# Kernel optimization log

Measured on AMD Instinct MI355X. Metric: run time of the kernel, lower is better.

The kernel has to match this reference:

```python
"""Two-layer interleaved hybrid decoder trunk (Jamba / Qwen3-Next-style interleaving).

Layer i uses token mixer (i mod 2): layer 0 = gated linear attention (GLA, chunked),
layer 1 = multi-head latent attention (DeepSeek-V3-style MLA with low-rank q/kv and a
decoupled rotary key). Each mixer branch is widened Mamba-block style: its single combined
input projection also emits a SiLU gate path of the branch width that multiplies the branch
output before the single output projection. Sandwich RMSNorm around every sub-layer
(Gemma-2 style); the post-norm output is added to the residual.

Inputs:  x (BATCH, SEQ, D_MODEL) float32, positions (BATCH, SEQ) int32, per-layer weights.
Output:  (BATCH, SEQ, D_MODEL).
"""
import jax, jax.numpy as jnp
from jax import lax

D_MODEL = 2048
BATCH = 1
SEQ = 8192
DEPTH = 2

N_MIXERS = 2
NORM_EPS = 1e-6

GLA_HEADS = 4
GLA_QK = D_MODEL // 2
GLA_V = D_MODEL
GLA_DK = GLA_QK // GLA_HEADS
GLA_DV = GLA_V // GLA_HEADS
GLA_GATE_RANK = 16
GLA_GATE_TAU = 16.0
GLA_CHUNK = 64
GLA_IN = 2 * GLA_QK + 2 * GLA_V + GLA_GATE_RANK

MLA_HEADS = 16
MLA_Q_RANK = 512
MLA_KV_RANK = 512
MLA_NOPE = 128
MLA_ROPE = 64
MLA_V = 128
MLA_WIDTH = MLA_HEADS * MLA_V
MLA_IN = MLA_Q_RANK + MLA_KV_RANK + MLA_ROPE + MLA_WIDTH
ROPE_THETA = 10000.0
Q_BLOCK = 128


def rms_norm(x, g, eps=NORM_EPS):
    xf = x.astype(jnp.float32)
    y = xf * lax.rsqrt(jnp.mean(xf * xf, axis=-1, keepdims=True) + eps)
    return (y * g.astype(jnp.float32)).astype(x.dtype)


def _to_chunks(t, n_chunks):
    B, S, H, D = t.shape
    return t.reshape(B, n_chunks, S // n_chunks, H, D).transpose(0, 3, 1, 2, 4)


def gla_mixer(h, w_in, w_gk2, b_gk, g_onorm, w_out):
    B, S, _ = h.shape
    nC = S // GLA_CHUNK
    proj = h @ w_in
    q, k, v, gate, gk_low = jnp.split(
        proj, [GLA_QK, 2 * GLA_QK, 2 * GLA_QK + GLA_V, 2 * GLA_QK + 2 * GLA_V], axis=-1)
    gk = gk_low @ w_gk2 + b_gk
    log_a = jax.nn.log_sigmoid(gk.astype(jnp.float32)) / GLA_GATE_TAU

    q = _to_chunks(q.reshape(B, S, GLA_HEADS, GLA_DK), nC) * (GLA_DK ** -0.5)
    k = _to_chunks(k.reshape(B, S, GLA_HEADS, GLA_DK), nC)
    v = _to_chunks(v.reshape(B, S, GLA_HEADS, GLA_DV), nC)
    log_a = _to_chunks(log_a.reshape(B, S, GLA_HEADS, GLA_DK), nC)

    b = jnp.cumsum(log_a, axis=3)
    b_last = b[..., -1:, :]
    q_e = q * jnp.exp(b)
    k_e = k * jnp.exp(-b)
    k_last = k * jnp.exp(b_last - b)

    A = jnp.einsum('bhncd,bhnsd->bhncs', q_e, k_e)
    causal = jnp.tril(jnp.ones((GLA_CHUNK, GLA_CHUNK), dtype=bool))
    A = jnp.where(causal, A, 0.0)
    o_intra = jnp.einsum('bhncs,bhnsv->bhncv', A, v.astype(A.dtype))

    def step(state, xs):
        q_c, kl_c, v_c, dl_c = xs
        o_c = jnp.einsum('bhcd,bhdv->bhcv', q_c, state)
        state = state * dl_c[..., :, None] + jnp.einsum('bhcd,bhcv->bhdv', kl_c, v_c)
        return state, o_c

    state0 = jnp.zeros((B, GLA_HEADS, GLA_DK, GLA_DV), dtype=jnp.float32)
    xs = (jnp.moveaxis(q_e, 2, 0).astype(jnp.float32),
          jnp.moveaxis(k_last, 2, 0).astype(jnp.float32),
          jnp.moveaxis(v, 2, 0).astype(jnp.float32),
          jnp.moveaxis(jnp.exp(b_last[..., 0, :]), 2, 0).astype(jnp.float32))
    _, o_inter = lax.scan(step, state0, xs)
    o = o_intra + jnp.moveaxis(o_inter, 0, 2)

    o = o.transpose(0, 2, 3, 1, 4).reshape(B, S, GLA_HEADS, GLA_DV).astype(h.dtype)
    o = rms_norm(o, g_onorm).reshape(B, S, GLA_V)
    return (o * jax.nn.silu(gate)) @ w_out


def _rope(t, cos, sin):
    half = t.shape[-1] // 2
    t1, t2 = t[..., :half], t[..., half:]
    return jnp.concatenate([t1 * cos - t2 * sin, t2 * cos + t1 * sin], axis=-1)


def mla_mixer(h, positions, w_in, g_qa, w_qb, g_kva, w_kvb, w_out):
    B, S, _ = h.shape
    proj = h @ w_in
    c_q, c_kv, k_rope, gate = jnp.split(
        proj, [MLA_Q_RANK, MLA_Q_RANK + MLA_KV_RANK, MLA_Q_RANK + MLA_KV_RANK + MLA_ROPE], axis=-1)
    q = (rms_norm(c_q, g_qa) @ w_qb).reshape(B, S, MLA_HEADS, MLA_NOPE + MLA_ROPE)
    kv = (rms_norm(c_kv, g_kva) @ w_kvb).reshape(B, S, MLA_HEADS, MLA_NOPE + MLA_V)
    q_nope, q_rope = q[..., :MLA_NOPE], q[..., MLA_NOPE:]
    k_nope, v = kv[..., :MLA_NOPE], kv[..., MLA_NOPE:]

    inv_freq = ROPE_THETA ** (-jnp.arange(0, MLA_ROPE, 2, dtype=jnp.float32) / MLA_ROPE)
    ang = positions.astype(jnp.float32)[..., None] * inv_freq
    cos, sin = jnp.cos(ang), jnp.sin(ang)
    q_rope = _rope(q_rope, cos[:, :, None, :], sin[:, :, None, :]).astype(h.dtype)
    k_rope = _rope(k_rope, cos, sin).astype(h.dtype)
    q = jnp.concatenate([q_nope, q_rope], axis=-1)
    k = jnp.concatenate(
        [k_nope, jnp.broadcast_to(k_rope[:, :, None, :], (B, S, MLA_HEADS, MLA_ROPE))], axis=-1)
    scale = (MLA_NOPE + MLA_ROPE) ** -0.5

    n_blocks = S // Q_BLOCK
    q_blocks = q.reshape(B, n_blocks, Q_BLOCK, MLA_HEADS, -1).transpose(1, 0, 2, 3, 4)
    starts = jnp.arange(n_blocks, dtype=jnp.int32) * Q_BLOCK
    k_idx = jnp.arange(S, dtype=jnp.int32)

    def attend(args):
        qb, start = args
        s = jnp.einsum('bqhd,bkhd->bhqk', qb, k).astype(jnp.float32) * scale
        q_idx = start + jnp.arange(Q_BLOCK, dtype=jnp.int32)
        s = jnp.where(k_idx[None, :] <= q_idx[:, None], s, jnp.finfo(jnp.float32).min)
        p = jax.nn.softmax(s, axis=-1).astype(v.dtype)
        return jnp.einsum('bhqk,bkhv->bqhv', p, v)

    o = lax.map(attend, (q_blocks, starts))
    o = o.transpose(1, 0, 2, 3, 4).reshape(B, S, MLA_WIDTH)
    return (o * jax.nn.silu(gate)) @ w_out


def setup_inputs(seed: int = 0) -> dict:
    key = jax.random.key(seed)
    ks = jax.random.split(key, 16)

    def w(k, shape):
        return jax.random.normal(k, shape, jnp.float32) * (shape[0] ** -0.5)

    def gain(k, n):
        return 1.0 + 0.05 * jax.random.normal(k, (n,), jnp.float32)

    x = jax.random.normal(ks[0], (BATCH, SEQ, D_MODEL), jnp.float32)
    positions = jnp.broadcast_to(jnp.arange(SEQ, dtype=jnp.int32)[None, :], (BATCH, SEQ))
    return {
        "x": x,
        "positions": positions,
        "l0_pre_norm": gain(ks[1], D_MODEL),
        "l0_gla_w_in": w(ks[2], (D_MODEL, GLA_IN)),
        "l0_gla_w_gk2": w(ks[3], (GLA_GATE_RANK, GLA_QK)),
        "l0_gla_b_gk": 0.1 * jax.random.normal(ks[4], (GLA_QK,), jnp.float32),
        "l0_gla_g_onorm": gain(ks[5], GLA_DV),
        "l0_gla_w_out": w(ks[6], (GLA_V, D_MODEL)),
        "l0_post_norm": gain(ks[7], D_MODEL),
        "l1_pre_norm": gain(ks[8], D_MODEL),
        "l1_mla_w_in": w(ks[9], (D_MODEL, MLA_IN)),
        "l1_mla_g_qa": gain(ks[10], MLA_Q_RANK),
        "l1_mla_w_qb": w(ks[11], (MLA_Q_RANK, MLA_HEADS * (MLA_NOPE + MLA_ROPE))),
        "l1_mla_g_kva": gain(ks[12], MLA_KV_RANK),
        "l1_mla_w_kvb": w(ks[13], (MLA_KV_RANK, MLA_HEADS * (MLA_NOPE + MLA_V))),
        "l1_mla_w_out": w(ks[14], (MLA_WIDTH, D_MODEL)),
        "l1_post_norm": gain(ks[15], D_MODEL),
    }


def reference(x, positions,
              l0_pre_norm, l0_gla_w_in, l0_gla_w_gk2, l0_gla_b_gk, l0_gla_g_onorm, l0_gla_w_out,
              l0_post_norm,
              l1_pre_norm, l1_mla_w_in, l1_mla_g_qa, l1_mla_w_qb, l1_mla_g_kva, l1_mla_w_kvb,
              l1_mla_w_out, l1_post_norm):
    layers = [
        (l0_pre_norm, (l0_gla_w_in, l0_gla_w_gk2, l0_gla_b_gk, l0_gla_g_onorm, l0_gla_w_out),
         l0_post_norm),
        (l1_pre_norm, (l1_mla_w_in, l1_mla_g_qa, l1_mla_w_qb, l1_mla_g_kva, l1_mla_w_kvb,
                       l1_mla_w_out), l1_post_norm),
    ]
    for i in range(DEPTH):
        g_pre, params, g_post = layers[i]
        h = rms_norm(x, g_pre)
        if i % N_MIXERS == 0:
            y = gla_mixer(h, *params)
        else:
            y = mla_mixer(h, positions, *params)
        x = x + rms_norm(y, g_post)
    return x
```

## Files before the change

kernel.hip:

```cpp
#include <hip/hip_runtime.h>
#include <hip/hip_cooperative_groups.h>
#include <stdint.h>
#include <math.h>
#include <stdio.h>
namespace cg = cooperative_groups;

#ifndef MEGA
#define MEGA 1
#endif

typedef __attribute__((ext_vector_type(8))) short bf16x8;
typedef __attribute__((ext_vector_type(4))) short s16x4;
typedef __attribute__((ext_vector_type(16))) float f32x16;
typedef unsigned short bf16_t;
#define DI __device__ __forceinline__
#define MFMA32(a, b, c) __builtin_amdgcn_mfma_f32_32x32x16_bf16((a), (b), (c), 0, 0, 0)

constexpr int S_ = 8192;
constexpr size_t MiB = (size_t)1 << 20;
constexpr size_t OFF_WIN0T = 0;
constexpr size_t OFF_WOUT0T = 25 * MiB;
constexpr size_t OFF_WIN1T = 33 * MiB;
constexpr size_t OFF_WQBT = 46 * MiB;
constexpr size_t OFF_WKVBT = 49 * MiB;
// ... 179 lines not shown
  X##b0 = *(const uint4*)(bg + (ko_)); X##b1 = *(const uint4*)(bg + (size_t)64 * ldb + (ko_));
#define L_STORE(X, base_)                                                                                \
  *(uint4*)((base_) + lds_w) = X##a0; *(uint4*)((base_) + lds_w + 4096) = X##a1;                         \
  *(uint4*)((base_) + lds_w + 8192) = X##a2; *(uint4*)((base_) + lds_w + 12288) = X##a3;                 \
  *(uint4*)((base_) + 16384 + lds_w) = X##b0; *(uint4*)((base_) + 16384 + lds_w + 4096) = X##b1;         \
  if (SUMSQ) { q0 += sq8(X##a0); q1 += sq8(X##a1); q2 += sq8(X##a2); q3 += sq8(X##a3); }
#define G_READ(F, base_, c_)                                                                             \
  F##0 = *(const bf16x8*)((base_) + a_off + (c_)); F##1 = *(const bf16x8*)((base_) + a_off + 32 * 64 + (c_));              \
  F##2 = *(const bf16x8*)((base_) + a_off + 64 * 64 + (c_)); F##3 = *(const bf16x8*)((base_) + a_off + 96 * 64 + (c_));    \
  F##4 = *(const bf16x8*)((base_) + b_off + (c_)); F##5 = *(const bf16x8*)((base_) + b_off + 32 * 64 + (c_));
#define G_MMA(a0, a1, a2, a3, b0, b1)                                                                    \
    if (SWAP) {                                                                                          \
      acc[0][0] = MFMA32(b0, a0, acc[0][0]); acc[0][1] = MFMA32(b1, a0, acc[0][1]);                      \
      acc[1][0] = MFMA32(b0, a1, acc[1][0]); acc[1][1] = MFMA32(b1, a1, acc[1][1]);                      \
      acc[2][0] = MFMA32(b0, a2, acc[2][0]); acc[2][1] = MFMA32(b1, a2, acc[2][1]);                      \
      acc[3][0] = MFMA32(b0, a3, acc[3][0]); acc[3][1] = MFMA32(b1, a3, acc[3][1]);                      \
    } else {                                                                                             \
      acc[0][0] = MFMA32(a0, b0, acc[0][0]); acc[0][1] = MFMA32(a0, b1, acc[0][1]);                      \
      acc[1][0] = MFMA32(a1, b0, acc[1][0]); acc[1][1] = MFMA32(a1, b1, acc[1][1]);                      \
      acc[2][0] = MFMA32(a2, b0, acc[2][0]); acc[2][1] = MFMA32(a2, b1, acc[2][1]);                      \
      acc[3][0] = MFMA32(a3, b0, acc[3][0]); acc[3][1] = MFMA32(a3, b1, acc[3][1]);                      \
    }
#define G_MMA6(F) G_MMA(F##0, F##1, F##2, F##3, F##4, F##5)
  float q0 = 0.f, q1 = 0.f, q2 = 0.f, q3 = 0.f;
  const int sw = (r >> 2) & 3;
  const int a_off = (wm * 128 + r) * 64, b_off = 16384 + (wn * 64 + r) * 64;
  const int c0 = (h ^ sw) << 4, c1 = ((2 + h) ^ sw) << 4;
  const int nk = K >> 5;
  G_LOAD(p, 0)
  L_STORE(p, smem)
  G_LOAD(p, 32)
  __syncthreads();
  G_READ(fa, smem, c0)
  G_READ(fb, smem, c1)
  G_MMA6(fa)
  asm volatile("" ::: "memory");
  __builtin_amdgcn_sched_barrier(0);
  L_STORE(p, smem + 24576)
  {
    const int kn = ((2 < nk) ? 2 : (nk - 1)) * 32;
    G_LOAD(p, kn)
  }
  __syncthreads();
  for (int kt = 0; kt < nk - 1; kt++) {
    const char* nb = smem + ((kt + 1) & 1) * 24576;
    G_READ(fa, nb, c0)
    G_MMA6(fb)
    G_READ(fb, nb, c1)
    G_MMA6(fa)
    __builtin_amdgcn_sched_group_barrier(0x100, 6, 0);
    __builtin_amdgcn_sched_group_barrier(0x008, 8, 0);
    __builtin_amdgcn_sched_group_barrier(0x100, 6, 0);
    __builtin_amdgcn_sched_group_barrier(0x008, 8, 0);
    asm volatile("" ::: "memory");
    __builtin_amdgcn_sched_barrier(0);
    if (kt + 2 < nk) {
      L_STORE(p, smem + (kt & 1) * 24576)
    }
    {
      const int kn = ((kt + 3 < nk) ? (kt + 3) : (nk - 1)) * 32;
      G_LOAD(p, kn)
    }
    __syncthreads();
  }
  G_MMA6(fb)
#undef G_LOAD
#undef L_STORE
#undef G_READ
#undef G_MMA
#undef G_MMA6
  if (SUMSQ) {
    q0 += __shfl_xor(q0, 1); q1 += __shfl_xor(q1, 1); q2 += __shfl_xor(q2, 1); q3 += __shfl_xor(q3, 1);
    q0 += __shfl_xor(q0, 2); q1 += __shfl_xor(q1, 2); q2 += __shfl_xor(q2, 2); q3 += __shfl_xor(q3, 2);
    if (kc == 0) {
      float* rf = (float*)(smem + 49152);
      const float ik = 1.f / (float)K;
      rf[lrow] = rsqrtf(q0 * ik + 1e-6f); rf[lrow + 64] = rsqrtf(q1 * ik + 1e-6f);
      rf[lrow + 128] = rsqrtf(q2 * ik + 1e-6f); rf[lrow + 192] = rsqrtf(q3 * ik + 1e-6f);
    }
    __syncthreads();
  }
}

#define EPI_LOOP_BEGIN                                                                                           \
  {                                                                                                              \
    const int lane_ = TID & 63, w_ = TID >> 6, wm_ = w_ >> 1, wn_ = w_ & 1, r_ = lane_ & 31, h_ = lane_ >> 5; \
    _Pragma("unroll") for (int mt = 0; mt < 4; mt++) _Pragma("unroll") for (int nt = 0; nt < 2; nt++)          \
        _Pragma("unroll") for (int i = 0; i < 16; i++) {                                                         \
      const float v = acc[mt][nt][i];
#define EPI_COORD_NS const int row = m0 + wm_ * 128 + mt * 32 + crow(i, h_); const int col = n0 + wn_ * 64 + nt * 32 + r_;
#define EPI_COORD_SW const int row = m0 + wm_ * 128 + mt * 32 + r_; const int col = n0 + wn_ * 64 + nt * 32 + crow(i, h_);
#define EPI_LOOP_END }}

DI void phase_gemm_in0(const Params& p, char* smem, int bid, int nblk) {
  char* ws = opaque_ptr(p.ws);
  const bf16_t* A = (const bf16_t*)(ws + OFF_H);
  const bf16_t* B = (const bf16_t*)(ws + OFF_WIN0T);
  bf16_t* QK = (bf16_t*)(ws + OFF_QK0);
  bf16_t* V0T = (bf16_t*)(ws + OFF_V0T);
  bf16_t* G0 = (bf16_t*)(ws + OFF_G0);
  float* GKL = (float*)(ws + OFF_GKLOW);
  for (int tile = bid; tile < 32 * 48; tile += nblk) {
    const int mi = tile & 31, ni = tile >> 5;
    const int m0 = mi * 256, n0 = ni * 128;
    f32x16 acc[4][2];
    if (ni >= 16) {
      if (ni < 32) {
        gemm_main<true>(acc, A, 2048, B, 2048, 2048, m0, n0, smem);
        EPI_LOOP_BEGIN EPI_COORD_SW
          V0T[(size_t)(col - 2048) * S_ + row] = (bf16_t)f2bf(v);
        EPI_LOOP_END
      } else {
        gemm_main<false>(acc, A, 2048, B, 2048, 2048, m0, n0, smem);
        EPI_LOOP_BEGIN EPI_COORD_NS
          G0[(size_t)row * 2048 + (col - 4096)] = (bf16_t)f2bf(silu(v));
        EPI_LOOP_END
      }
    } else {
      gemm_main<false>(acc, A, 2048, B, 2048, 2048, m0, n0, smem);
      EPI_LOOP_BEGIN EPI_COORD_NS
        QK[(size_t)row * 2048 + col] = (bf16_t)f2bf(v);
      EPI_LOOP_END
    }
  }
  {
    typedef __attribute__((ext_vector_type(4))) float f32x4_t;
    const int t = TID, lane = t & 63, w = t >> 6, l15 = lane & 15, quad = lane >> 4;
    float* red = (float*)smem;
    for (int item = bid; item < 512; item += nblk) {
      const bf16_t* ap = A + (size_t)(item * 16 + l15) * 2048 + 512 * w + 8 * quad;
      const bf16_t* bp = B + (size_t)(6144 + l15) * 2048 + 512 * w + 8 * quad;
      f32x4_t c = {0.f, 0.f, 0.f, 0.f};
#pragma unroll
      for (int s = 0; s < 16; s++) {
        const bf16x8 a = *(const bf16x8*)(ap + 32 * s);
        const bf16x8 b = *(const bf16x8*)(bp + 32 * s);
        c = __builtin_amdgcn_mfma_f32_16x16x32_bf16(a, b, c, 0, 0, 0);
      }
      __syncthreads();
#pragma unroll
      for (int j = 0; j < 4; j++) red[(w * 16 + quad * 4 + j) * 16 + l15] = c[j];
      __syncthreads();
      const float v = red[t] + red[256 + t] + red[512 + t] + red[768 + t];
      GKL[(size_t)item * 256 + t] = v;
    }
  }
}

DI void phase_gla_prep(const Params& p, char* smem, int bid, int nblk) {
  char* ws = opaque_ptr(p.ws);
  const int t = TID, lane = t & 63, w = t >> 6, r = lane & 31, h = lane >> 5;
  const bf16_t* QK = (const bf16_t*)(ws + OFF_QK0);
  const float* GKL = (const float*)(ws + OFF_GKLOW);
  bf16_t* QE = (bf16_t*)(ws + OFF_QE);
  bf16_t* KLT = (bf16_t*)(ws + OFF_KLT);
  bf16_t* AM = (bf16_t*)(ws + OFF_AM);
  float* DEC = (float*)(ws + OFF_DECAY);
  if (bid == 0 && t == 0) { ((int*)(ws + OFF_CTR))[0] = 0; ((int*)(ws + OFF_CTR))[1] = 0; }
  char* lq = smem;
  char* lk = smem + 32768;
  for (int tile = bid; tile < 512; tile += nblk) {
    const int n = tile >> 2, head = tile & 3, t0 = n * 64, d = t, col = head * 256 + d;
    float w2[16];
#pragma unroll
    for (int j = 0; j < 16; j++) w2[j] = p.w_gk2[j * 1024 + col];
    const float bias = p.b_gk[col];
    float b = 0.f;
    const int dperm = (d & ~15) | ((d & 3) | ((d & 4) << 1) | ((d & 8) >> 1));
    for (int c8 = 0; c8 < 8; c8++) {
      float bj[8], qv[8], kv[8];
#pragma unroll
      for (int j = 0; j < 8; j++) {
        const int c = c8 * 8 + j;
        const float4* gl = (const float4*)(GKL + (size_t)(t0 + c) * 16);
        float4 g0 = gl[0], g1 = gl[1], g2 = gl[2], g3 = gl[3];
        float gk = bias + g0.x * w2[0] + g0.y * w2[1] + g0.z * w2[2] + g0.w * w2[3] + g1.x * w2[4] + g1.y * w2[5] + g1.z * w2[6] + g1.w * w2[7]
                 + g2.x * w2[8] + g2.y * w2[9] + g2.z * w2[10] + g2.w * w2[11] + g3.x * w2[12] + g3.y * w2[13] + g3.z * w2[14] + g3.w * w2[15];
        float la = (fminf(gk, 0.f) - __logf(1.f + __expf(-fabsf(gk)))) * (1.f / 16.f);
        b += la;
        bj[j] = b;
        qv[j] = bf2f(QK[(size_t)(t0 + c) * 2048 + col]);
        kv[j] = bf2f(QK[(size_t)(t0 + c) * 2048 + 1024 + col]);
      }
      unsigned klp[4];
#pragma unroll
      for (int j = 0; j < 8; j++) {
        const int c = c8 * 8 + j;
        const float qe = qv[j] * 0.0625f * __expf(bj[j]);
        const float ke = kv[j] * __expf(-bj[j]);
        const unsigned qeb = f2bf(qe), keb = f2bf(ke), klb = keb;
        const int lo = c * 512 + ((((d >> 3) ^ (c & 15))) << 4) + (d & 7) * 2;
        *(unsigned short*)(lq + lo) = (unsigned short)qeb;
        *(unsigned short*)(lk + lo) = (unsigned short)keb;
        QE[(size_t)(t0 + c) * 1024 + head * 256 + dperm] = (bf16_t)qeb;
        if (j & 1) klp[j >> 1] |= klb << 16; else klp[j >> 1] = klb;
      }
      uint4 o; o.x = klp[0]; o.y = klp[1]; o.z = klp[2]; o.w = klp[3];
      *(uint4*)(KLT + (size_t)(head * 256 + d) * S_ + t0 + c8 * 8) = o;
    }
    DEC[(size_t)(n * 4 + head) * 256 + d] = __expf(b);
    __syncthreads();
    {
// ... 164 lines not shown
        for (int g = 0; g < 4; g++) {
          const float4 dv = *(const float4*)(ldec + (n & 1) * 256 + 64 * w + 32 * dt + 8 * g + 4 * h);
          St[dt][4 * g + 0] *= dv.x; St[dt][4 * g + 1] *= dv.y;
          St[dt][4 * g + 2] *= dv.z; St[dt][4 * g + 3] *= dv.w;
        }
      }
      if (more) {
        const int tn = (n + 1) * 64;
#pragma unroll
        for (int s = 0; s < 4; s++) vf[s] = *(const bf16x8*)(v_p + tn + 16 * s);
#pragma unroll
        for (int dt = 0; dt < 2; dt++) {
#pragma unroll
          for (int s = 0; s < 4; s++) kl[dt][s] = *(const bf16x8*)(kl_p + (size_t)dt * 32 * S_ + tn + 16 * s);
        }
      }
      ldec[((n + 1) & 1) * 256 + t] = decn;
#pragma unroll
      for (int ct = 0; ct < 2; ct++)
#pragma unroll
        for (int i = 0; i < 16; i++) lo[(w * 64 + ct * 32 + crow(i, h)) * 32 + r] = o[ct][i];
      __syncthreads();
      {
        const int c = t >> 2, vg = (t & 3) * 8;
        float4 s0 = *(const float4*)(lo + c * 32 + vg), s1 = *(const float4*)(lo + c * 32 + vg + 4);
#pragma unroll
        for (int ww = 1; ww < 4; ww++) {
          float4 x0 = *(const float4*)(lo + (ww * 64 + c) * 32 + vg), x1 = *(const float4*)(lo + (ww * 64 + c) * 32 + vg + 4);
          s0.x += x0.x; s0.y += x0.y; s0.z += x0.z; s0.w += x0.w; s1.x += x1.x; s1.y += x1.y; s1.z += x1.z; s1.w += x1.w;
        }
        uint4 ov; ov.x = pack2(s0.x, s0.y); ov.y = pack2(s0.z, s0.w); ov.z = pack2(s1.x, s1.y); ov.w = pack2(s1.z, s1.w);
        *(uint4*)(o_p + (size_t)n * 64 * 2048) = ov;
      }
      __syncthreads();
    }
  }
}

DI void phase_og(const Params& p, char* smem, int bid, int nblk) {
  char* ws = opaque_ptr(p.ws);
  const int t = TID, lane = t & 63, w = t >> 6;
  const bf16_t* O0 = (const bf16_t*)(ws + OFF_QK0);
  const bf16_t* G0 = (const bf16_t*)(ws + OFF_G0);
  bf16_t* OG = (bf16_t*)(ws + OFF_H);
  const float4* gp = (const float4*)(p.g_onorm + lane * 8);
  const float4 ga = gp[0], gb = gp[1];
  for (int token = bid; token < S_; token += 4 * nblk) {
    uint4 ov[4], gv[4];
#pragma unroll
    for (int u = 0; u < 4; u++) {
      const int tk = token + u * nblk;
      const size_t off = (size_t)(tk < S_ ? tk : token) * 2048 + w * 512 + lane * 8;
      ov[u] = ld_nt((const uint4*)(O0 + off));
      gv[u] = ld_nt((const uint4*)(G0 + off));
    }
#pragma unroll
    for (int u = 0; u < 4; u++) {
      const int tk = token + u * nblk;
      const size_t off = (size_t)tk * 2048 + w * 512 + lane * 8;
      const float f0 = bflo(ov[u].x), f1 = bfhi(ov[u].x), f2 = bflo(ov[u].y), f3 = bfhi(ov[u].y);
      const float f4 = bflo(ov[u].z), f5 = bfhi(ov[u].z), f6 = bflo(ov[u].w), f7 = bfhi(ov[u].w);
      float ss = f0 * f0 + f1 * f1 + f2 * f2 + f3 * f3 + f4 * f4 + f5 * f5 + f6 * f6 + f7 * f7;
      ss = wave_sum(ss);
      const float rinv = rsqrtf(ss * (1.f / 512.f) + 1e-6f);
      uint4 o;
      o.x = pack2(f0 * rinv * ga.x * bflo(gv[u].x), f1 * rinv * ga.y * bfhi(gv[u].x));
      o.y = pack2(f2 * rinv * ga.z * bflo(gv[u].y), f3 * rinv * ga.w * bfhi(gv[u].y));
      o.z = pack2(f4 * rinv * gb.x * bflo(gv[u].z), f5 * rinv * gb.y * bfhi(gv[u].z));
      o.w = pack2(f6 * rinv * gb.z * bflo(gv[u].w), f7 * rinv * gb.w * bfhi(gv[u].w));
      if (tk < S_) *(uint4*)(OG + off) = o;
    }
  }
}

DI void phase_gemm_out(const Params& p, char* smem, int bid, int nblk, size_t off_w) {
  char* ws = opaque_ptr(p.ws);
  const bf16_t* A = (const bf16_t*)(ws + OFF_H);
  const bf16_t* B = (const bf16_t*)(ws + off_w);
  bf16_t* Y = (bf16_t*)(ws + OFF_Y);
  for (int tile = bid; tile < 32 * 16; tile += nblk) {
    const int mi = tile & 31, ni = tile >> 5;
    const int m0 = mi * 256, n0 = ni * 128;
    f32x16 acc[4][2];
    gemm_main<false>(acc, A, 2048, B, 2048, 2048, m0, n0, smem);
    EPI_LOOP_BEGIN EPI_COORD_NS
      Y[(size_t)row * 2048 + col] = (bf16_t)f2bf(v);
    EPI_LOOP_END
  }
}

DI void phase_post0(const Params& p, char* smem, int bid, int nblk) {
  char* ws = opaque_ptr(p.ws);
  const int t = TID, lane = t & 63, w = t >> 6;
  const bf16_t* Y = (const bf16_t*)(ws + OFF_Y);
  const float4* gpo = (const float4*)p.l0_post + lane;
  const float4* gpr = (const float4*)p.l1_pre + lane;
  for (int row = bid * 4 + w; row < S_; row += nblk * 4) {
    const uint2* yr = (const uint2*)(Y + (size_t)row * 2048) + lane;
    const float4* xr = (const float4*)(p.x + (size_t)row * 2048) + lane;
    float4 yv[8], xv[8];
#pragma unroll
    for (int j = 0; j < 8; j++) { const uint2 u = ld_nt(yr + j * 64); yv[j].x = bflo(u.x); yv[j].y = bfhi(u.x); yv[j].z = bflo(u.y); yv[j].w = bfhi(u.y); xv[j] = ld_nt(xr + j * 64); }
    float ss = 0.f;
#pragma unroll
    for (int j = 0; j < 8; j++) ss += yv[j].x * yv[j].x + yv[j].y * yv[j].y + yv[j].z * yv[j].z + yv[j].w * yv[j].w;
    ss = wave_sum(ss);
    const float rinv = rsqrtf(ss * (1.f / 2048.f) + 1e-6f);
    float4* outr = (float4*)(p.out + (size_t)row * 2048) + lane;
    float s2 = 0.f;
#pragma unroll
    for (int j = 0; j < 8; j++) {
      const float4 g = gpo[j * 64];
      xv[j].x += yv[j].x * rinv * g.x; xv[j].y += yv[j].y * rinv * g.y; xv[j].z += yv[j].z * rinv * g.z; xv[j].w += yv[j].w * rinv * g.w;
      outr[j * 64] = xv[j];
      s2 += xv[j].x * xv[j].x + xv[j].y * xv[j].y + xv[j].z * xv[j].z + xv[j].w * xv[j].w;
    }
    s2 = wave_sum(s2);
    const float r2 = rsqrtf(s2 * (1.f / 2048.f) + 1e-6f);
    uint2* hr = (uint2*)(ws + OFF_H + (size_t)row * 4096) + lane;
#pragma unroll
    for (int j = 0; j < 8; j++) {
      const float4 g = gpr[j * 64];
      uint2 o; o.x = pack2(xv[j].x * r2 * g.x, xv[j].y * r2 * g.y); o.y = pack2(xv[j].z * r2 * g.z, xv[j].w * r2 * g.w);
      hr[j * 64] = o;
    }
  }
}

DI void phase_gemm_in1(const Params& p, char* smem, int bid, int nblk) {
  char* ws = opaque_ptr(p.ws);
  const bf16_t* A = (const bf16_t*)(ws + OFF_H);
  const bf16_t* B = (const bf16_t*)(ws + OFF_WIN1T);
  bf16_t* CQ = (bf16_t*)(ws + OFF_CQ);
  bf16_t* CKV = (bf16_t*)(ws + OFF_CKV);
  bf16_t* KR = (bf16_t*)(ws + OFF_KR);
  const float* cs = (const float*)(ws + OFF_CS);
  bf16_t* G1 = (bf16_t*)(ws + OFF_QK0);
  for (int tile = bid; tile < 32 * 25; tile += nblk) {
    const int mi = tile & 31, ni = tile >> 5;
    const int m0 = mi * 256, n0 = ni * 128;
    f32x16 acc[4][2];
    gemm_main<false>(acc, A, 2048, B, 2048, 2048, m0, n0, smem);
    if (ni < 4) {
      EPI_LOOP_BEGIN EPI_COORD_NS
        CQ[(size_t)row * 512 + col] = (bf16_t)f2bf(v);
      EPI_LOOP_END
    } else if (ni < 8) {
      EPI_LOOP_BEGIN EPI_COORD_NS
        CKV[(size_t)row * 512 + (col - 512)] = (bf16_t)f2bf(v);
      EPI_LOOP_END
    } else if (ni == 8 && ((TID >> 6) & 1) == 0) {
      const int lane_ = TID & 63, w_ = TID >> 6, wm_ = w_ >> 1, r_ = lane_ & 31, h_ = lane_ >> 5;
#pragma unroll
      for (int mt = 0; mt < 4; mt++)
#pragma unroll
        for (int i = 0; i < 16; i++) {
          const int row = m0 + wm_ * 128 + mt * 32 + crow(i, h_);
          const float t1 = acc[mt][0][i], t2 = acc[mt][1][i];
          const float c = cs[row * 64 + r_], sn = cs[row * 64 + 32 + r_];
          KR[(size_t)row * 64 + r_] = (bf16_t)f2bf(t1 * c - t2 * sn);
          KR[(size_t)row * 64 + 32 + r_] = (bf16_t)f2bf(t2 * c + t1 * sn);
        }
    } else {
      EPI_LOOP_BEGIN EPI_COORD_NS
        if (col < 3136) G1[(size_t)row * 2048 + (col - 1088)] = (bf16_t)f2bf(silu(v));
      EPI_LOOP_END
    }
  }
}

DI void phase_gemm_qkv(const Params& p, char* smem, int bid, int nblk) {
  char* ws = opaque_ptr(p.ws);
  const bf16_t* CQ = (const bf16_t*)(ws + OFF_CQ);
  const bf16_t* CKV = (const bf16_t*)(ws + OFF_CKV);
  const bf16_t* WQ = (const bf16_t*)(ws + OFF_WQBT);
  const bf16_t* WKV = (const bf16_t*)(ws + OFF_WKVBT);
  const float* cs = (const float*)(ws + OFF_CS);
  bf16_t* Q = (bf16_t*)(ws + OFF_Q);
  bf16_t* KN = (bf16_t*)(ws + OFF_KN);
  bf16_t* VT = (bf16_t*)(ws + OFF_VT);
  const float qscale = 0.07216878364870322f * 1.4426950408889634f;
  const int ntq = 32 * 24, ntkv = 32 * 32;
  for (int tile = bid; tile < ntq + ntkv; tile += nblk) {
    f32x16 acc[4][2];
    if (tile < ntq) {
      const int mi = tile & 31, ni = tile >> 5;
      const int m0 = mi * 256, n0 = ni * 128;
      gemm_main<false, true>(acc, CQ, 512, WQ, 512, 512, m0, n0, smem);
      const float* rf = (const float*)(smem + 49152);
      const int lane_ = TID & 63, w_ = TID >> 6, wm_ = w_ >> 1, wn_ = w_ & 1, r_ = lane_ & 31, h_ = lane_ >> 5;
      const int cb = n0 + wn_ * 64;
      const int head = cb / 192, jb = cb - head * 192;
      if (jb == 128) {
#pragma unroll
        for (int mt = 0; mt < 4; mt++)
#pragma unroll
          for (int i = 0; i < 16; i++) {
            const int row = m0 + wm_ * 128 + mt * 32 + crow(i, h_);
            const float sc = rf[row - m0] * qscale;
            const float t1 = acc[mt][0][i] * sc, t2 = acc[mt][1][i] * sc;
            const float c = cs[row * 64 + r_], s = cs[row * 64 + 32 + r_];
            bf16_t* qp = Q + ((size_t)head * S_ + row) * 192 + 128;
            qp[r_] = (bf16_t)f2bf(t1 * c - t2 * s);
            qp[32 + r_] = (bf16_t)f2bf(t2 * c + t1 * s);
          }
      } else {
#pragma unroll
        for (int mt = 0; mt < 4; mt++)
#pragma unroll
          for (int nt = 0; nt < 2; nt++)
#pragma unroll
            for (int i = 0; i < 16; i++) {
              const int row = m0 + wm_ * 128 + mt * 32 + crow(i, h_);
              const float sc = rf[row - m0] * qscale;
              Q[((size_t)head * S_ + row) * 192 + jb + nt * 32 + r_] = (bf16_t)f2bf(acc[mt][nt][i] * sc);
            }
      }
    } else {
      const int tl = tile - ntq;
      const int mi = tl & 31, ni = tl >> 5;
      const int m0 = mi * 256, n0 = ni * 128;
      const int head = ni >> 1;
      if (ni & 1) {
        gemm_main<true, true>(acc, CKV, 512, WKV, 512, 512, m0, n0, smem);
        const float* rf = (const float*)(smem + 49152);
// ... 197 lines not shown
constexpr unsigned DUP_MASK = 0u;
DI void run_phase(int ph, const Params& p, char* smem, int bid, int nblk, int rep) {
  switch (ph) {
    case 0: phase_prep(p, smem, bid, nblk); break;
    case 1: phase_gemm_in0(p, smem, bid, nblk); break;
    case 2: phase_gla_prep(p, smem, bid, nblk); break;
    case 3: phase_gla_local(p, smem, bid, nblk); break;
    case 4: phase_gla_scan(p, smem, bid, nblk); break;
    case 5: phase_og(p, smem, bid, nblk); break;
    case 6: phase_gemm_out(p, smem, bid, nblk, OFF_WOUT0T); break;
    case 7: phase_post0(p, smem, bid, nblk); break;
    case 8: phase_gemm_in1(p, smem, bid, nblk); break;
    case 9: phase_gemm_qkv(p, smem, bid, nblk); break;
    case 10: phase_attn(p, smem, bid, nblk, rep); break;
    case 11: phase_gemm_out(p, smem, bid, nblk, OFF_WOUT1T); break;
    case 12: phase_final(p, smem, bid, nblk); break;
  }
}

#define XB_TMO      128
#define XB_XCNT(j)  (256  + 64 * (j))
#define XB_XSUB(j)  (1280 + 64 * (j))
#define XB_XGEN(j)  (2304 + 64 * (j))
#define XB_TOP      3328
#define XB_TOPGEN   3392
#define XCD_BAR_WORDS 3456
#define XB_SPIN_CAP (1u << 20)
#define LAS __attribute__((address_space(3)))
DI unsigned xb_ld(unsigned* p) { return __hip_atomic_load(p, __ATOMIC_RELAXED, __HIP_MEMORY_SCOPE_AGENT); }
DI unsigned xb_add(unsigned* p, unsigned v) { return __hip_atomic_fetch_add(p, v, __ATOMIC_RELAXED, __HIP_MEMORY_SCOPE_AGENT); }
DI unsigned xb_xcc_id() { return (unsigned)__builtin_amdgcn_s_getreg((3 << 11) | 20) & 0xFu; }
#define XB_SPIN(cond, bar) do { unsigned _sp = 0; while (cond) { __builtin_amdgcn_s_sleep(1); \
    if ((++_sp & 255u) == 0u) { if (xb_ld(&(bar)[XB_TMO])) break; if (_sp > XB_SPIN_CAP) { atomicAdd(&(bar)[XB_TMO], 1u); break; } } } } while (0)
struct XcdBarrier { unsigned* bar; unsigned x; volatile LAS unsigned* st; };
DI XcdBarrier xcd_barrier_post(unsigned* bar, volatile LAS unsigned* st) {
  XcdBarrier b; b.bar = bar; b.x = xb_xcc_id(); b.st = st;
  if (threadIdx.x == 0) (void)xb_add(&bar[XB_XCNT(b.x)], 1u);
  return b;
}
DI void xcd_barrier_complete(unsigned* bar, unsigned x, unsigned& nloc, unsigned& nx) {
  const unsigned G = gridDim.x * gridDim.y * gridDim.z;
  unsigned sum, cnt, mine, sp = 0u;
  for (;;) {
    sum = 0u; cnt = 0u; mine = 0u;
#pragma unroll
    for (unsigned j = 0; j < 16; ++j) { const unsigned c = xb_ld(&bar[XB_XCNT(j)]); sum += c; cnt += (c > 0u) ? 1u : 0u; mine = (j == x) ? c : mine; }
    if (sum == G) break;
    __builtin_amdgcn_s_sleep(1);
    if ((++sp & 255u) == 0u) { if (xb_ld(&bar[XB_TMO])) break; if (sp > XB_SPIN_CAP) { atomicAdd(&bar[XB_TMO], 1u); break; } }
  }
  nloc = mine > 0u ? mine : 1u; nx = cnt > 0u ? cnt : 1u;
}
DI void xcd_barrier(const XcdBarrier& b) {
  asm volatile("s_waitcnt vmcnt(0)" ::: "memory");
  __syncthreads();
  if (threadIdx.x == 0) {
    unsigned* bar = b.bar;
    __builtin_amdgcn_s_waitcnt(0);
    unsigned nloc, nx;
    xcd_barrier_complete(bar, b.x, nloc, nx);
    const unsigned old = xb_add(&bar[XB_XSUB(b.x)], 1u);
    const unsigned gen = old / nloc;
    if (old + 1u == (gen + 1u) * nloc) {
      __builtin_amdgcn_fence(__ATOMIC_RELEASE, "agent");
      asm volatile("s_waitcnt vmcnt(0)" ::: "memory");
      const unsigned og = xb_add(&bar[XB_TOP], 1u);
      const unsigned tg = og / nx;
      if (og + 1u == (tg + 1u) * nx) xb_add(&bar[XB_TOPGEN], 1u);
      else XB_SPIN(xb_ld(&bar[XB_TOPGEN]) == tg, bar);
      __builtin_amdgcn_fence(__ATOMIC_ACQUIRE, "agent");
      xb_add(&bar[XB_XGEN(b.x)], 1u);
      asm volatile("s_waitcnt vmcnt(0)" ::: "memory");
    } else {
      XB_SPIN(xb_ld(&bar[XB_XGEN(b.x)]) == gen, bar);
      __builtin_amdgcn_fence(__ATOMIC_ACQUIRE, "agent");
      asm volatile("s_waitcnt vmcnt(0)" ::: "memory");
    }
  }
  __syncthreads();
}

#if MEGA
__global__ void __launch_bounds__(256, 2) mega_kernel(Params p) {
  __shared__ __attribute__((aligned(16))) char smem[65536];
  cg::grid_group grid = cg::this_grid();
  const int bid = blockIdx.x, nblk = gridDim.x;
  (void)xcd_barrier_post((unsigned*)(p.ws + OFF_BAR), (volatile LAS unsigned*)0);
#pragma nounroll
  for (int ph = 0; ph < NPHASE; ph++) {
    int phv = ph;
    asm volatile("" : "+s"(phv));
    run_phase(phv, p, smem, bid, nblk, 0);
    if (p.ws == nullptr) grid.sync();
    { XcdBarrier xb; xb.bar = (unsigned*)(opaque_ptr(p.ws) + OFF_BAR); xb.x = xb_xcc_id(); xb.st = (volatile LAS unsigned*)0; xcd_barrier(xb); }
    if ((DUP_MASK >> ph) & 1u) {
      run_phase(phv, p, smem, bid, nblk, 1);
      { XcdBarrier xb; xb.bar = (unsigned*)(opaque_ptr(p.ws) + OFF_BAR); xb.x = xb_xcc_id(); xb.st = (volatile LAS unsigned*)0; xcd_barrier(xb); }
    }
  }
}
#endif

#if !MEGA
template <int PH>
__global__ void __launch_bounds__(256, 2) phase_kernel_t(Params p) {
  __shared__ __attribute__((aligned(16))) char smem[65536];
  run_phase(PH, p, smem, blockIdx.x, gridDim.x, 0);
}
#endif

extern "C" void kernel_launch(void* const* d_in, const int* in_sizes, int n_in, void* d_out, int out_size, void* d_ws,
                              size_t ws_size, hipStream_t stream) {
  Params p{};
  p.x = (const float*)d_in[0]; p.pos = (const int*)d_in[1]; p.l0_pre = (const float*)d_in[2]; p.w_in0 = (const float*)d_in[3];
  p.w_gk2 = (const float*)d_in[4]; p.b_gk = (const float*)d_in[5]; p.g_onorm = (const float*)d_in[6]; p.w_out0 = (const float*)d_in[7];
  p.l0_post = (const float*)d_in[8]; p.l1_pre = (const float*)d_in[9]; p.w_in1 = (const float*)d_in[10]; p.g_qa = (const float*)d_in[11];
  p.w_qb = (const float*)d_in[12]; p.g_kva = (const float*)d_in[13]; p.w_kvb = (const float*)d_in[14]; p.w_out1 = (const float*)d_in[15];
  p.l1_post = (const float*)d_in[16];
  p.out = (float*)d_out; p.ws = (char*)d_ws;
  for (int i = 0; i < 32; i++) p.invf[i] = (float)pow(10000.0, -(double)i / 32.0);
#if MEGA
  static int grid_blocks = 0;
  if (!grid_blocks) {
    int dev = 0, cus = 0, per_cu = 0;
    hipGetDevice(&dev);
    hipDeviceGetAttribute(&cus, hipDeviceAttributeMultiprocessorCount, dev);
    hipOccupancyMaxActiveBlocksPerMultiprocessor(&per_cu, mega_kernel, 256, 0);
    if (per_cu > 2) per_cu = 2;
    if (per_cu < 1) per_cu = 1;
    grid_blocks = cus * per_cu;
  }
  hipMemsetAsync((char*)d_ws + OFF_BAR, 0, XCD_BAR_WORDS * 4, stream);
  void* args[] = {&p};
  hipError_t e = hipLaunchCooperativeKernel((void*)mega_kernel, dim3(grid_blocks), dim3(256), args, 0, stream);
  if (e != hipSuccess) fprintf(stderr, "cooperative launch failed: %s (grid %d)\n", hipGetErrorString(e), grid_blocks);
#else
#define LPH(N) hipLaunchKernelGGL(phase_kernel_t<N>, dim3(512), dim3(256), 0, stream, p);
  LPH(0) LPH(1) LPH(2) LPH(3) LPH(4) LPH(5) LPH(6) LPH(7) LPH(8) LPH(9) LPH(10) LPH(11) LPH(12)
#undef LPH
#endif
}
```

Measured before the change: 1.476 ms.

## Use direct global-to-LDS loads with triple-buffered pipeline in main GEMMs

Adds a GEMM mainloop variant that moves A/B tiles straight from global memory into LDS with global_load_lds, using a three-stage ring buffer with swizzled columns and raw waitcnt/barrier sync. All dense projection GEMMs (layer-0 input, output projections, layer-1 input) switch to it. The aim is to drop the VGPR staging and LDS store instructions and to hide more load latency. LDS per block grows from 64 KiB to 72 KiB, which may limit how many blocks fit per CU under the two-block launch bound.

```diff
diff --git a/kernel.hip b/kernel.hip
--- a/kernel.hip
+++ b/kernel.hip
@@ -285,6 +285,86 @@
   }
 }
 
+template <bool SWAP>
+DI void gemm_main_dma(f32x16 (&acc)[4][2], const bf16_t* A, int lda, const bf16_t* B, int ldb, int K,
+                      int m0, int n0, char* smem) {
+  const int t = TID, lane = t & 63, w = t >> 6, wm = w >> 1, wn = w & 1, r = lane & 31, h = lane >> 5;
+#pragma unroll
+  for (int a = 0; a < 4; a++)
+#pragma unroll
+    for (int b = 0; b < 2; b++)
+#pragma unroll
+      for (int i = 0; i < 16; i++) acc[a][b][i] = 0.f;
+  const int drow = lane >> 2, dc = (lane & 3) ^ ((lane >> 4) & 3);
+  const bf16_t* ad = A + (size_t)(m0 + 16 * w + drow) * lda + dc * 8;
+  const bf16_t* bd = B + (size_t)(n0 + 16 * w + drow) * ldb + dc * 8;
+  typedef __attribute__((address_space(3))) unsigned lds_u32;
+#define DMA_TILE(base_, ko_)                                                                                      \
+  {                                                                                                               \
+    lds_u32* l_ = (lds_u32*)((base_) + w * 1024);                                                                 \
+    __builtin_amdgcn_global_load_lds((const unsigned*)(ad + (ko_)), l_, 16, 0, 0);                                \
+    __builtin_amdgcn_global_load_lds((const unsigned*)(ad + (size_t)64 * lda + (ko_)), l_ + 1024, 16, 0, 0);      \
+    __builtin_amdgcn_global_load_lds((const unsigned*)(ad + (size_t)128 * lda + (ko_)), l_ + 2048, 16, 0, 0);     \
+    __builtin_amdgcn_global_load_lds((const unsigned*)(ad + (size_t)192 * lda + (ko_)), l_ + 3072, 16, 0, 0);     \
+    __builtin_amdgcn_global_load_lds((const unsigned*)(bd + (ko_)), l_ + 4096, 16, 0, 0);                         \
+    __builtin_amdgcn_global_load_lds((const unsigned*)(bd + (size_t)64 * ldb + (ko_)), l_ + 5120, 16, 0, 0);      \
+  }
+  bf16x8 fa0, fa1, fa2, fa3, fa4, fa5, fb0, fb1, fb2, fb3, fb4, fb5;
+#define G_READ(F, base_, c_)                                                                             \
+  F##0 = *(const bf16x8*)((base_) + a_off + (c_)); F##1 = *(const bf16x8*)((base_) + a_off + 32 * 64 + (c_));              \
+  F##2 = *(const bf16x8*)((base_) + a_off + 64 * 64 + (c_)); F##3 = *(const bf16x8*)((base_) + a_off + 96 * 64 + (c_));    \
+  F##4 = *(const bf16x8*)((base_) + b_off + (c_)); F##5 = *(const bf16x8*)((base_) + b_off + 32 * 64 + (c_));
+#define G_MMA(a0, a1, a2, a3, b0, b1)                                                                    \
+    if (SWAP) {                                                                                          \
+      acc[0][0] = MFMA32(b0, a0, acc[0][0]); acc[0][1] = MFMA32(b1, a0, acc[0][1]);                      \
+      acc[1][0] = MFMA32(b0, a1, acc[1][0]); acc[1][1] = MFMA32(b1, a1, acc[1][1]);                      \
+      acc[2][0] = MFMA32(b0, a2, acc[2][0]); acc[2][1] = MFMA32(b1, a2, acc[2][1]);                      \
+      acc[3][0] = MFMA32(b0, a3, acc[3][0]); acc[3][1] = MFMA32(b1, a3, acc[3][1]);                      \
+    } else {                                                                                             \
+      acc[0][0] = MFMA32(a0, b0, acc[0][0]); acc[0][1] = MFMA32(a0, b1, acc[0][1]);                      \
+      acc[1][0] = MFMA32(a1, b0, acc[1][0]); acc[1][1] = MFMA32(a1, b1, acc[1][1]);                      \
+      acc[2][0] = MFMA32(a2, b0, acc[2][0]); acc[2][1] = MFMA32(a2, b1, acc[2][1]);                      \
+      acc[3][0] = MFMA32(a3, b0, acc[3][0]); acc[3][1] = MFMA32(a3, b1, acc[3][1]);                      \
+    }
+#define G_MMA6(F) G_MMA(F##0, F##1, F##2, F##3, F##4, F##5)
+  const int sw = (r >> 2) & 3;
+  const int a_off = (wm * 128 + r) * 64, b_off = 16384 + (wn * 64 + r) * 64;
+  const int c0 = (h ^ sw) << 4, c1 = ((2 + h) ^ sw) << 4;
+  const int nk = K >> 5;
+#define RAW_BAR() asm volatile("s_waitcnt lgkmcnt(0)\n\ts_barrier" ::: "memory")
+  DMA_TILE(smem, 0)
+  DMA_TILE(smem + 24576, 32)
+  asm volatile("s_waitcnt vmcnt(6)" ::: "memory");
+  RAW_BAR();
+  DMA_TILE(smem + 49152, 64)
+  G_READ(fa, smem, c0)
+  G_READ(fb, smem, c1)
+  G_MMA6(fa)
+  asm volatile("s_waitcnt vmcnt(6)" ::: "memory");
+  RAW_BAR();
+  int o_cur = 0, o_nxt = 24576;
+  for (int kt = 0; kt < nk - 1; kt++) {
+    const bool more = (kt + 3 < nk);
+    if (more) DMA_TILE(smem + o_cur, (kt + 3) * 32)
+    const char* nb = smem + o_nxt;
+    G_READ(fa, nb, c0)
+    G_MMA6(fb)
+    G_READ(fb, nb, c1)
+    G_MMA6(fa)
+    if (more) asm volatile("s_waitcnt vmcnt(6)" ::: "memory");
+    else asm volatile("s_waitcnt vmcnt(0)" ::: "memory");
+    RAW_BAR();
+    o_cur = o_nxt; o_nxt = (o_nxt == 49152) ? 0 : o_nxt + 24576;
+  }
+  G_MMA6(fb)
+  __syncthreads();
+#undef RAW_BAR
+#undef DMA_TILE
+#undef G_READ
+#undef G_MMA
+#undef G_MMA6
+}
+
 #define EPI_LOOP_BEGIN                                                                                           \
   {                                                                                                              \
     const int lane_ = TID & 63, w_ = TID >> 6, wm_ = w_ >> 1, wn_ = w_ & 1, r_ = lane_ & 31, h_ = lane_ >> 5; \
@@ -309,18 +389,18 @@
     f32x16 acc[4][2];
     if (ni >= 16) {
       if (ni < 32) {
-        gemm_main<true>(acc, A, 2048, B, 2048, 2048, m0, n0, smem);
+        gemm_main_dma<true>(acc, A, 2048, B, 2048, 2048, m0, n0, smem);
         EPI_LOOP_BEGIN EPI_COORD_SW
           V0T[(size_t)(col - 2048) * S_ + row] = (bf16_t)f2bf(v);
         EPI_LOOP_END
       } else {
-        gemm_main<false>(acc, A, 2048, B, 2048, 2048, m0, n0, smem);
+        gemm_main_dma<false>(acc, A, 2048, B, 2048, 2048, m0, n0, smem);
         EPI_LOOP_BEGIN EPI_COORD_NS
           G0[(size_t)row * 2048 + (col - 4096)] = (bf16_t)f2bf(silu(v));
         EPI_LOOP_END
       }
     } else {
-      gemm_main<false>(acc, A, 2048, B, 2048, 2048, m0, n0, smem);
+      gemm_main_dma<false>(acc, A, 2048, B, 2048, 2048, m0, n0, smem);
       EPI_LOOP_BEGIN EPI_COORD_NS
         QK[(size_t)row * 2048 + col] = (bf16_t)f2bf(v);
       EPI_LOOP_END
@@ -651,7 +731,7 @@
     const int mi = tile & 31, ni = tile >> 5;
     const int m0 = mi * 256, n0 = ni * 128;
     f32x16 acc[4][2];
-    gemm_main<false>(acc, A, 2048, B, 2048, 2048, m0, n0, smem);
+    gemm_main_dma<false>(acc, A, 2048, B, 2048, 2048, m0, n0, smem);
     EPI_LOOP_BEGIN EPI_COORD_NS
       Y[(size_t)row * 2048 + col] = (bf16_t)f2bf(v);
     EPI_LOOP_END
@@ -709,7 +789,7 @@
     const int mi = tile & 31, ni = tile >> 5;
     const int m0 = mi * 256, n0 = ni * 128;
     f32x16 acc[4][2];
-    gemm_main<false>(acc, A, 2048, B, 2048, 2048, m0, n0, smem);
+    gemm_main_dma<false>(acc, A, 2048, B, 2048, 2048, m0, n0, smem);
     if (ni < 4) {
       EPI_LOOP_BEGIN EPI_COORD_NS
         CQ[(size_t)row * 512 + col] = (bf16_t)f2bf(v);
@@ -1073,7 +1153,7 @@
 
 #if MEGA
 __global__ void __launch_bounds__(256, 2) mega_kernel(Params p) {
-  __shared__ __attribute__((aligned(16))) char smem[65536];
+  __shared__ __attribute__((aligned(16))) char smem[73728];
   cg::grid_group grid = cg::this_grid();
   const int bid = blockIdx.x, nblk = gridDim.x;
   (void)xcd_barrier_post((unsigned*)(p.ws + OFF_BAR), (volatile LAS unsigned*)0);
@@ -1095,7 +1175,7 @@
 #if !MEGA
 template <int PH>
 __global__ void __launch_bounds__(256, 2) phase_kernel_t(Params p) {
-  __shared__ __attribute__((aligned(16))) char smem[65536];
+  __shared__ __attribute__((aligned(16))) char smem[73728];
   run_phase(PH, p, smem, blockIdx.x, gridDim.x, 0);
 }
 #endif
```

Result: no change. 1.476 ms (-0.0%).
